# Kernel tuning notes

Hardware: AMD Instinct MI355X
Metric: run time of the kernel (lower is better)

The kernel has to match this reference:

```python
import math
import jax, jax.numpy as jnp
from jax import lax

D_MODEL = 1024
BATCH = 16
SEQ = 2048
DEPTH = 4

GRID_W = 64
CTX_LEN = 256
N_EVEN = (DEPTH + 1) // 2
N_ODD = DEPTH // 2
EPS = 1e-6
CHUNK = 128
D_A = D_MODEL
A_GROUPS = 8
A_GROUP_DIM = D_A // A_GROUPS
D_B = D_MODEL
HYENA_ORDER = 2
SHORT_CONV = 3
FILTER_EMB = 33
FILTER_BANDS = (FILTER_EMB - 1) // 2
FILTER_HIDDEN = 64
DECAY_TARGET = 1e-2
FAST_DECAY_PCT = 0.3
SLOW_DECAY_PCT = 1.5
MIN_DECAY = math.log(DECAY_TARGET) / SLOW_DECAY_PCT
MAX_DECAY = math.log(DECAY_TARGET) / FAST_DECAY_PCT
D_IN_EVEN = 2 * D_A + (HYENA_ORDER + 1) * D_B
HEAD_DIM = 128
N_HEADS = D_MODEL // HEAD_DIM
N_KV_HEADS = 2
GQA_GROUP = N_HEADS // N_KV_HEADS
Q_BLOCK = 128
ROPE_THETA = 10000.0
D_QKV = (N_HEADS + 2 * N_KV_HEADS) * HEAD_DIM
D_FF = ((8 * D_MODEL + 3 * 256 - 1) // (3 * 256)) * 256


def rmsnorm(x, g):
    xf = x.astype(jnp.float32)
    y = xf * lax.rsqrt(jnp.mean(xf * xf, axis=-1, keepdims=True) + EPS)
    return (y * g.astype(jnp.float32)).astype(x.dtype)


def layernorm(x, g, b):
    xf = x.astype(jnp.float32)
    mu = jnp.mean(xf, axis=-1, keepdims=True)
    var = jnp.mean(jnp.square(xf - mu), axis=-1, keepdims=True)
    y = (xf - mu) * lax.rsqrt(var + 1e-5)
    return (y * g.astype(jnp.float32) + b.astype(jnp.float32)).astype(x.dtype)


def adaln(cond, w_mod, b_mod):
    return jnp.split(jax.nn.silu(cond) @ w_mod + b_mod, 6, axis=-1)


def modulate(x, g, shift, scale):
    return rmsnorm(x, g) * (1 + scale) + shift


def swiglu(h, w_gu, w_down):
    gate, up = jnp.split(h @ w_gu, 2, axis=-1)
    return (jax.nn.silu(gate) * up) @ w_down


def axial_rope_tables(n):
    rows = n // GRID_W
    row = jnp.repeat(jnp.arange(rows), GRID_W).astype(jnp.float32)
    col = jnp.tile(jnp.arange(GRID_W), rows).astype(jnp.float32)
    half = HEAD_DIM // 2
    inv = ROPE_THETA ** (-jnp.arange(0, half, 2, dtype=jnp.float32) / half)
    ang = jnp.concatenate([row[:, None] * inv, col[:, None] * inv], axis=-1)
    return jnp.cos(ang), jnp.sin(ang)


def apply_rope(x, cos, sin):
    shape = (x.shape[1],) + (1,) * (x.ndim - 3) + (cos.shape[-1],)
    cs, sn = cos.reshape(shape), sin.reshape(shape)
    x1, x2 = jnp.split(x, 2, axis=-1)
    return jnp.concatenate([x1 * cs - x2 * sn, x2 * cs + x1 * sn], axis=-1)


def hyena_filter_freqs(n, w1, b1, w2, b2, w3, freq):
    f32 = jnp.float32
    t = jnp.linspace(0.0, 1.0, n, dtype=f32)[:, None]
    w = (2.0 * math.pi / n) * jnp.arange(n, dtype=f32)[:, None]
    bands = jnp.linspace(1e-4, FILTER_BANDS - 1, FILTER_BANDS, dtype=f32)[None, :]
    ang = bands * w
    z = jnp.concatenate([t, jnp.cos(ang), -jnp.sin(ang)], axis=-1)
    freq = freq.astype(f32)
    hid = jnp.sin(freq[0] * (z @ w1.astype(f32) + b1.astype(f32)))
    hid = jnp.sin(freq[1] * (hid @ w2.astype(f32) + b2.astype(f32)))
    h = (hid @ w3.astype(f32)).reshape(n, 2, HYENA_ORDER, D_B)
    deltas = jnp.abs(jnp.linspace(MIN_DECAY, MAX_DECAY, D_B, dtype=f32))
    h = h * jnp.exp(-t[:, :, None, None] * deltas)
    h_circ = jnp.concatenate(
        [h[:, 0], jnp.zeros((1, HYENA_ORDER, D_B), f32), h[:0:-1, 1]], axis=0)
    h_circ = h_circ / jnp.sum(jnp.abs(h_circ), axis=0, keepdims=True)
    return jnp.fft.rfft(h_circ, axis=0)


def bidir_long_conv(z, h_freq, skip):
    n = z.shape[1]
    zf = z.astype(jnp.float32)
    y = jnp.fft.irfft(jnp.fft.rfft(zf, n=2 * n, axis=1) * h_freq, n=2 * n, axis=1)[:, :n]
    return (y + zf * skip.astype(jnp.float32)).astype(z.dtype)


def centred_short_conv(z, w, b):
    n = z.shape[1]
    pad = SHORT_CONV // 2
    zp = jnp.pad(z, ((0, 0), (pad, pad), (0, 0)))
    return sum(zp[:, k:k + n] * w[k] for k in range(SHORT_CONV)) + b


def gmlp_hyena_mixer(h, h_freq, w_in, ln_g, ln_b, w_s, b_s, conv_w, conv_b, skip, w_out):
    bsz, n, _ = h.shape
    proj = h @ w_in
    u, v = jnp.split(jax.nn.gelu(proj[..., :2 * D_A], approximate=False), 2, axis=-1)
    v = layernorm(v, ln_g, ln_b).reshape(bsz, n // CHUNK, CHUNK, A_GROUPS, A_GROUP_DIM)
    sv = jnp.einsum('gpq,bkqgc->bkpgc', w_s, v) + b_s.T[None, None, :, :, None]
    y_a = u * sv.reshape(bsz, n, D_A)
    hb = centred_short_conv(proj[..., 2 * D_A:], conv_w, conv_b)
    vb, x1, x2 = jnp.split(hb, 3, axis=-1)
    z = x1 * bidir_long_conv(vb, h_freq[:, 0], skip[0])
    z = x2 * bidir_long_conv(z, h_freq[:, 1], skip[1])
    return jnp.concatenate([y_a, z], axis=-1) @ w_out


def gqa_block(q, k, v):
    s = jnp.einsum('bqkgd,bskd->bkgqs', q, k) * (HEAD_DIM ** -0.5)
    p = jax.nn.softmax(s, axis=-1)
    return jnp.einsum('bkgqs,bskd->bqkgd', p, v)


def attention_mixer(h_lat, h_ctx, w_qkv, q_g, k_g, w_o, cos, sin, need_ctx_out):
    def project(h, with_q):
        bsz, n, _ = h.shape
        nq = N_HEADS * HEAD_DIM
        nk = N_KV_HEADS * HEAD_DIM
        w = w_qkv if with_q else w_qkv[:, nq:]
        qkv = h @ w
        off = nq if with_q else 0
        k = rmsnorm(qkv[..., off:off + nk].reshape(bsz, n, N_KV_HEADS, HEAD_DIM), k_g).astype(jnp.float32)
        v = qkv[..., off + nk:].reshape(bsz, n, N_KV_HEADS, HEAD_DIM).astype(jnp.float32)
        q = None
        if with_q:
            q = rmsnorm(qkv[..., :nq].reshape(bsz, n, N_KV_HEADS, GQA_GROUP, HEAD_DIM), q_g).astype(jnp.float32)
        return q, k, v

    bsz, n, _ = h_lat.shape
    q_l, k_l, v_l = project(h_lat, True)
    q_l, k_l = apply_rope(q_l, cos, sin), apply_rope(k_l, cos, sin)
    q_c, k_c, v_c = project(h_ctx, need_ctx_out)
    k_all = jnp.concatenate([k_c, k_l], axis=1)
    v_all = jnp.concatenate([v_c, v_l], axis=1)
    n_blk = n // Q_BLOCK
    q_blocks = q_l.reshape(bsz, n_blk, Q_BLOCK, N_KV_HEADS, GQA_GROUP, HEAD_DIM).swapaxes(0, 1)
    o_l = lax.map(lambda qb: gqa_block(qb, k_all, v_all), q_blocks)
    o_l = o_l.swapaxes(0, 1).reshape(bsz, n, N_HEADS * HEAD_DIM).astype(h_lat.dtype) @ w_o
    o_c = None
    if need_ctx_out:
        n_c = h_ctx.shape[1]
        o_c = gqa_block(q_c, k_c, v_c).reshape(bsz, n_c, N_HEADS * HEAD_DIM).astype(h_ctx.dtype) @ w_o
    return o_l, o_c


def setup_inputs(seed: int = 0) -> dict:
    key = jax.random.key(seed)
    ks = iter(jax.random.split(key, 40))
    f32 = jnp.float32

    def nrm(shape, scale):
        return jax.random.normal(next(ks), shape, f32) * scale

    def gain(shape):
        return 1.0 + nrm(shape, 0.01)

    return {
        'x': nrm((BATCH, SEQ, D_MODEL), 1.0),
        'c': nrm((BATCH, D_MODEL), 1.0),
        'ctx': nrm((BATCH, CTX_LEN, D_MODEL), 1.0),
        'c_ctx': nrm((D_MODEL,), 1.0),
        'mod_w': nrm((DEPTH, D_MODEL, 6 * D_MODEL), 0.5 * D_MODEL ** -0.5),
        'mod_b': nrm((DEPTH, 6 * D_MODEL), 0.01),
        'norm1_g': gain((DEPTH, D_MODEL)),
        'norm2_g': gain((DEPTH, D_MODEL)),
        'ffn_w_gu': nrm((DEPTH, D_MODEL, 2 * D_FF), D_MODEL ** -0.5),
        'ffn_w_down': nrm((DEPTH, D_FF, D_MODEL), D_FF ** -0.5),
        'even_w_in': nrm((N_EVEN, D_MODEL, D_IN_EVEN), D_MODEL ** -0.5),
        'gmlp_ln_g': gain((N_EVEN, D_A)),
        'gmlp_ln_b': nrm((N_EVEN, D_A), 0.01),
        'gmlp_w_s': nrm((N_EVEN, A_GROUPS, CHUNK, CHUNK), CHUNK ** -0.5),
        'gmlp_b_s': gain((N_EVEN, A_GROUPS, CHUNK)),
        'hyena_conv_w': nrm((N_EVEN, SHORT_CONV, (HYENA_ORDER + 1) * D_B), SHORT_CONV ** -0.5),
        'hyena_conv_b': nrm((N_EVEN, (HYENA_ORDER + 1) * D_B), 0.01),
        'hyena_f_w1': nrm((N_EVEN, FILTER_EMB, FILTER_HIDDEN), FILTER_EMB ** -0.5),
        'hyena_f_b1': nrm((N_EVEN, FILTER_HIDDEN), 0.1),
        'hyena_f_w2': nrm((N_EVEN, FILTER_HIDDEN, FILTER_HIDDEN), FILTER_HIDDEN ** -0.5),
        'hyena_f_b2': nrm((N_EVEN, FILTER_HIDDEN), 0.1),
        'hyena_f_w3': nrm((N_EVEN, FILTER_HIDDEN, 2 * HYENA_ORDER * D_B), FILTER_HIDDEN ** -0.5),
        'hyena_freq': gain((N_EVEN, 2, FILTER_HIDDEN)),
        'hyena_skip': nrm((N_EVEN, HYENA_ORDER, D_B), 0.1),
        'even_w_out': nrm((N_EVEN, D_A + D_B, D_MODEL), (D_A + D_B) ** -0.5),
        'attn_w_qkv': nrm((N_ODD, D_MODEL, D_QKV), D_MODEL ** -0.5),
        'attn_q_g': gain((N_ODD, HEAD_DIM)),
        'attn_k_g': gain((N_ODD, HEAD_DIM)),
        'attn_w_o': nrm((N_ODD, N_HEADS * HEAD_DIM, D_MODEL), (N_HEADS * HEAD_DIM) ** -0.5),
        'final_g': gain((D_MODEL,)),
    }


def reference(x, c, ctx, c_ctx, mod_w, mod_b, norm1_g, norm2_g, ffn_w_gu, ffn_w_down,
              even_w_in, gmlp_ln_g, gmlp_ln_b, gmlp_w_s, gmlp_b_s, hyena_conv_w, hyena_conv_b,
              hyena_f_w1, hyena_f_b1, hyena_f_w2, hyena_f_b2, hyena_f_w3, hyena_freq, hyena_skip,
              even_w_out, attn_w_qkv, attn_q_g, attn_k_g, attn_w_o, final_g):
    n = x.shape[1]
    n_ctx = ctx.shape[1]
    cos, sin = axial_rope_tables(n)
    for layer in range(DEPTH):
        last = layer == DEPTH - 1
        is_even = layer % 2 == 0
        ctx_needed = (not last) or (not is_even)
        sh1, sc1, g1, sh2, sc2, g2 = adaln(c[:, None, :], mod_w[layer], mod_b[layer])
        h = modulate(x, norm1_g[layer], sh1, sc1)
        if ctx_needed:
            csh1, csc1, cg1, csh2, csc2, cg2 = adaln(c_ctx, mod_w[layer], mod_b[layer])
            hc = modulate(ctx, norm1_g[layer], csh1, csc1)
        if is_even:
            i = layer // 2
            filt = (hyena_f_w1[i], hyena_f_b1[i], hyena_f_w2[i], hyena_f_b2[i], hyena_f_w3[i], hyena_freq[i])
            prm = (even_w_in[i], gmlp_ln_g[i], gmlp_ln_b[i], gmlp_w_s[i], gmlp_b_s[i],
                   hyena_conv_w[i], hyena_conv_b[i], hyena_skip[i], even_w_out[i])
            y = gmlp_hyena_mixer(h, hyena_filter_freqs(n, *filt), *prm)
            yc = gmlp_hyena_mixer(hc, hyena_filter_freqs(n_ctx, *filt), *prm) if not last else None
        else:
            j = layer // 2
            y, yc = attention_mixer(h, hc, attn_w_qkv[j], attn_q_g[j], attn_k_g[j], attn_w_o[j],
                                    cos, sin, not last)
        x = x + g1 * y
        x = x + g2 * swiglu(modulate(x, norm2_g[layer], sh2, sc2), ffn_w_gu[layer], ffn_w_down[layer])
        if not last:
            ctx = ctx + cg1 * yc
            ctx = ctx + cg2 * swiglu(modulate(ctx, norm2_g[layer], csh2, csc2),
                                     ffn_w_gu[layer], ffn_w_down[layer])
    return rmsnorm(x, final_g)
```

## Files before the change

### kernel.hip

```cpp
#include <hip/hip_runtime.h>
#include <hip/hip_cooperative_groups.h>
#include <hip/hip_bf16.h>
#include <cstdio>
#include <cstdint>
namespace cg = cooperative_groups;

constexpr int DM = 1024, NB = 16, SEQ = 2048, CTXL = 256;
constexpr int NLAT = NB * SEQ, NCTX = NB * CTXL, NTOK = NLAT + NCTX;
constexpr int DFF = 2816, DIN = 5120, DQKV = 1536, SKV = CTXL + SEQ;
constexpr int MODW = 6 * DM;

__device__ __forceinline__ int OTID() { int t = threadIdx.x; asm volatile("" : "+v"(t)); return t; }
__device__ __forceinline__ int OBID() { int t = blockIdx.x; asm volatile("" : "+s"(t)); return t; }

namespace pg8 {
#define PG8_LAS __attribute__((address_space(3)))
typedef unsigned short bf16_t;
typedef short bf16x8 __attribute__((ext_vector_type(8)));
typedef float f32x4 __attribute__((ext_vector_type(4)));
typedef unsigned u32x4 __attribute__((ext_vector_type(4)));
constexpr int BM = 256, BK = 64, HALF = 128, HTB = HALF * BK * 2  , STAGE_BYTES = 8 * HTB, NXCD = 8, WGM = 4;

__host__ __device__ __forceinline__ int lds_byte(int r, int c) { const int st = (r >> 4) * 2 + (c >> 5), rr = r & 15, cc = c & 31, ob = rr * 64 + cc * 2; return st * 1024 + (ob ^ (((ob >> 9) & 1) << 5)); }
__host__ __device__ __forceinline__ void stage_rc(int b, int& R, int& C) { const int st = b / 1024, sb = b % 1024, swz = sb ^ (((sb >> 9) & 1) << 5); R = (st >> 1) * 16 + swz / 64; C = (st & 1) * 32 + (swz % 64) / 2; }
__host__ __device__ __forceinline__ int perm32(int rho) { const int n = rho >> 4, i = rho & 15; return 8 * (i >> 2) + 4 * n + (i & 3); }

struct Unit { int pm, pn; };
struct Gemm { const bf16_t* A; const bf16_t* Bt; int M, N, K; };

struct StaticOrder {
    int nM, nN, nwg, G, c;
    __host__ __device__ void init(int M, int N, int G_, int c_) { nM = M / BM; nN = N / BM; nwg = nM * nN; G = G_; c = c_; }
    __host__ __device__ bool next(int i, Unit& u) const {
        const long L = (long)i * G + c; if (L >= nwg) return false;
        int wgid = (int)L; { const int q = nwg / NXCD, r = nwg % NXCD, xcd = wgid % NXCD, off = wgid / NXCD; wgid = (xcd < r ? xcd * (q + 1) : r * (q + 1) + (xcd - r) * q) + off; }
        const int nig = WGM * nN, gid = wgid / nig, fm = gid * WGM, gsz = (nM - fm) < WGM ? (nM - fm) : WGM;
        u.pm = fm + ((wgid % nig) % gsz); u.pn = (wgid % nig) / gsz; return true;
    }
    __device__ __forceinline__ void a_ready(const Unit&) const {}
    __device__ __forceinline__ void done(const Unit&) const {}
};

__device__ __forceinline__ unsigned cvt_pk_bf16(float lo, float hi) { unsigned r; asm volatile("v_cvt_pk_bf16_f32 %0, %1, %2" : "=v"(r) : "v"(lo), "v"(hi)); return r; }
typedef float f32x2 __attribute__((ext_vector_type(2)));
__device__ __forceinline__ f32x2 gelu_pk(f32x2 v) {
    const f32x2 av = __builtin_elementwise_abs(v), d = av * 0.2316418882f + 1.0f;
    f32x2 t; t.x = __builtin_amdgcn_rcpf(d.x); t.y = __builtin_amdgcn_rcpf(d.y);
    f32x2 q = t * 0.5307027145f + (-0.7265760135f); q = q * t + 0.7107068705f; q = q * t + (-0.142248368f); q = q * t + 0.127414796f; q = q * t;
    const f32x2 s = (v * v) * (-0.72134752044f);
    f32x2 e; e.x = __builtin_amdgcn_exp2f(s.x); e.y = __builtin_amdgcn_exp2f(s.y);
    const f32x2 m = v * (q * e), r = v - m;
    f32x2 o; o.x = v.x < 0.f ? m.x : r.x; o.y = v.y < 0.f ? m.y : r.y; return o;
}
#define PG8_GAS __attribute__((address_space(1)))
__device__ __forceinline__ unsigned short f2bf_rne(float f) { unsigned u = __builtin_bit_cast(unsigned, f); return (unsigned short)((u + 0x7fffu + ((u >> 16) & 1u)) >> 16); }

__device__ __forceinline__ void rows_rinv(float (&rinv)[2][4], const float* ssq, int row0  , int fq) {
    f32x4 p[2][4];
#pragma unroll
    for (int ai = 0; ai < 2; ++ai)
#pragma unroll
        for (int m = 0; m < 4; ++m) p[ai][m] = *(const PG8_GAS f32x4*)(ssq + (size_t)(row0 + ai * HALF + m * 16) * 16 + 4 * fq);
#pragma unroll
    for (int ai = 0; ai < 2; ++ai)
#pragma unroll
        for (int m = 0; m < 4; ++m) { float s = (p[ai][m][0] + p[ai][m][1]) + (p[ai][m][2] + p[ai][m][3]); s += __shfl_xor(s, 16); s += __shfl_xor(s, 32); rinv[ai][m] = rsqrtf(s * (1.f / 1024.f) + 1e-6f); }
}
struct EpiE1 {
    static constexpr bool PERM = true, AFTER_DRAIN = false;
    bf16_t* UV; float* vst; bf16_t* pt_lat; bf16_t* pt_ctx; const float* ssq; const float* bias;
    __device__ __forceinline__ void operator()(const f32x4 (&acc)[2][2][4][2], const Unit& u, int wr, int wc, int fr_, int fq) const {
        int fr = fr_; asm volatile("" : "+v"(fr));
        const float* bp = bias + (size_t)(u.pm < 128 ? (u.pm >> 3) : 16) * 5120 + u.pn * BM + wc * 32 + 8 * fq;
        f32x4 bv[2][2];
#pragma unroll
        for (int bj = 0; bj < 2; ++bj)
#pragma unroll
            for (int n = 0; n < 2; ++n) bv[bj][n] = *(const PG8_GAS f32x4*)(bp + bj * HALF + 4 * n);
        float rv[2][4]; rows_rinv(rv, ssq, u.pm * BM + wr * 64 + fr, fq);
        if (u.pn < 8) {
            const int col0 = u.pn * BM + wc * 32 + 8 * fq;
            const bool isv = u.pn >= 4;
#pragma unroll
            for (int ai = 0; ai < 2; ++ai)
#pragma unroll
                for (int m = 0; m < 4; ++m) {
                    const int row = u.pm * BM + ai * HALF + wr * 64 + m * 16 + fr;
                    const float rinv = rv[ai][m];
                    float s = 0.f, q = 0.f;
#pragma unroll
                    for (int bj = 0; bj < 2; ++bj) {
                        const f32x4 v0 = acc[ai][bj][m][0] * rinv + bv[bj][0], v1 = acc[ai][bj][m][1] * rinv + bv[bj][1];
                        const f32x2 a = gelu_pk((f32x2){v0[0], v0[1]}), b = gelu_pk((f32x2){v0[2], v0[3]}), c = gelu_pk((f32x2){v1[0], v1[1]}), d = gelu_pk((f32x2){v1[2], v1[3]});
                        s += (a.x + a.y) + (b.x + b.y) + (c.x + c.y) + (d.x + d.y);
                        q += (a.x * a.x + a.y * a.y) + (b.x * b.x + b.y * b.y) + (c.x * c.x + c.y * c.y) + (d.x * d.x + d.y * d.y);
                        u32x4 w; w.x = cvt_pk_bf16(a.x, a.y); w.y = cvt_pk_bf16(b.x, b.y); w.z = cvt_pk_bf16(c.x, c.y); w.w = cvt_pk_bf16(d.x, d.y);
                        *(PG8_GAS u32x4*)(UV + (size_t)row * 2048 + col0 + bj * HALF) = w;
                    }
                    if (isv) {
                        s += __shfl_xor(s, 16); s += __shfl_xor(s, 32); q += __shfl_xor(q, 16); q += __shfl_xor(q, 32);
                        if (fq == 0) { f32x2 o; o.x = s; o.y = q; *(PG8_GAS f32x2*)(vst + ((size_t)row * 16 + (u.pn - 4) * 4 + wc) * 2) = o; }
                    }
                }
        } else {
            const int hc0 = (u.pn - 8) * BM + wc * 32 + 8 * fq;
            const bool isctx = u.pm >= 128;
            const int b = isctx ? u.pm - 128 : (u.pm >> 3), t0 = isctx ? 0 : (u.pm & 7) * 256, nseq = isctx ? 256 : 2048;
            bf16_t* base = (isctx ? pt_ctx : pt_lat) + (size_t)b * 3072 * nseq;
#pragma unroll
            for (int ai = 0; ai < 2; ++ai)
#pragma unroll
                for (int m = 0; m < 4; ++m) {
                    const int t = t0 + ai * HALF + wr * 64 + m * 16 + fr;
                    const float rinv = rv[ai][m];
                    const bool odd = (fr & 1) != 0;
#pragma unroll
// ... 601 lines not shown
            outp[(size_t)rr * N + n0 + cc] = sacc;
        }
        __syncthreads();
    }
}
__device__ __forceinline__ void xs_pass(ArgsP a, const float* xlat, const float* xctx, const float* g, const float* mods_l, int scoff, int wb, int nb) {
    const int lane = OTID() & 63, gw = wb * 8 + (OTID() >> 6), NGW = nb * 8;
    bf16_t* hm = (bf16_t*)(WSP(a) + WS_HMOD); float* ssq = (float*)(WSP(a) + WS_SSQ);
    for (int row0 = gw * 2; row0 < NTOK; row0 += NGW * 2) {
        f32x4 v[2][4];
#pragma unroll
        for (int q = 0; q < 2; ++q) { const int row = row0 + q; const float* xr = row < NLAT ? xlat + (size_t)row * 1024 : xctx + (size_t)(row - NLAT) * 1024;
#pragma unroll
            for (int j = 0; j < 4; ++j) v[q][j] = *(const f32x4*)(xr + 4 * lane + 256 * j); }
#pragma unroll
        for (int q = 0; q < 2; ++q) {
            const int row = row0 + q; const float* md = mods_l + (size_t)(row < NLAT ? (row >> 11) : 16) * MODW;
            float s = 0.f;
#pragma unroll
            for (int j = 0; j < 4; ++j) s += (v[q][j].x * v[q][j].x + v[q][j].y * v[q][j].y) + (v[q][j].z * v[q][j].z + v[q][j].w * v[q][j].w);
            s = wave_sum(s);
            if (lane < 16) ssq[(size_t)row * 16 + lane] = lane == 0 ? s : 0.f;
#pragma unroll
            for (int j = 0; j < 4; ++j) {
                const int c = 4 * lane + 256 * j;
                const f32x4 gg = *(const f32x4*)(g + c), sc = *(const f32x4*)(md + scoff + c);
                const f32x4 o = v[q][j] * gg * (sc + 1.f);
                u32x2 w; w.x = pk2(o.x, o.y); w.y = pk2(o.z, o.w);
                *(u32x2*)(hm + (size_t)row * 1024 + c) = w;
            }
        }
    }
}

__device__ __forceinline__ void norm_pass(ArgsP a, const float* xlat, const float* xctx, const float* g, const float* mods_l, int shoff, int scoff, int nrows) {
    const int lane = OTID() & 63, gw = OBID() * 8 + (OTID() >> 6), NGW = gridDim.x * 8;
    bf16_t* hm = (bf16_t*)(WSP(a) + WS_HMOD);
    for (int row = gw; row < nrows; row += NGW) {
        const float* xr = row < NLAT ? xlat + (size_t)row * 1024 : xctx + (size_t)(row - NLAT) * 1024;
        const float* md = mods_l + (size_t)(row < NLAT ? (row >> 11) : 16) * MODW;
        f32x4 v[4]; float s = 0.f;
#pragma unroll
        for (int j = 0; j < 4; ++j) { v[j] = *(const f32x4*)(xr + 4 * lane + 256 * j); s += (v[j].x * v[j].x + v[j].y * v[j].y) + (v[j].z * v[j].z + v[j].w * v[j].w); }
        const float rinv = rsqrtf(wave_sum(s) * (1.f / 1024.f) + 1e-6f);
#pragma unroll
        for (int j = 0; j < 4; ++j) {
            const int c = 4 * lane + 256 * j;
            const f32x4 gg = *(const f32x4*)(g + c), sc = *(const f32x4*)(md + scoff + c), sh = *(const f32x4*)(md + shoff + c);
            const f32x4 o = (v[j] * rinv) * gg * (sc + 1.f) + sh;
            u32x2 w; w.x = pk2(o.x, o.y); w.y = pk2(o.z, o.w);
            *(u32x2*)(hm + (size_t)row * 1024 + c) = w;
        }
    }
}
__device__ __forceinline__ void final_norm(ArgsP a) {
    const int lane = OTID() & 63, gw = OBID() * 8 + (OTID() >> 6), NGW = gridDim.x * 8;
    GAS float* outp = (GAS float*)a->out; const GAS float* fg = (const GAS float*)a->in[I_FG];
    for (int row0 = gw * 2; row0 < NLAT; row0 += NGW * 2) {
        f32x4 v[2][4];
#pragma unroll
        for (int q = 0; q < 2; ++q)
#pragma unroll
            for (int j = 0; j < 4; ++j) v[q][j] = *(const GAS f32x4*)(outp + (size_t)(row0 + q) * 1024 + 4 * lane + 256 * j);
#pragma unroll
        for (int q = 0; q < 2; ++q) {
            float s = 0.f;
#pragma unroll
            for (int j = 0; j < 4; ++j) s += (v[q][j].x * v[q][j].x + v[q][j].y * v[q][j].y) + (v[q][j].z * v[q][j].z + v[q][j].w * v[q][j].w);
            const float rinv = rsqrtf(wave_sum(s) * (1.f / 1024.f) + 1e-6f);
#pragma unroll
            for (int j = 0; j < 4; ++j) { const int c = 4 * lane + 256 * j; const f32x4 gg = *(const GAS f32x4*)(fg + c); *(GAS f32x4*)(outp + (size_t)(row0 + q) * 1024 + c) = (v[q][j] * rinv) * gg; }
        }
    }
}

template <int N_SEQ>
__device__ __forceinline__ void filt_out(ArgsP a, const float (&acc)[64], int colb, int chunk, int t, float tt, bool valid, int tid, int lane, int wave, float* inL, float* red) {
    const int dir = colb >> 11, order = (colb >> 10) & 1, c0 = colb & 1023;
    bf16_t* EF = (bf16_t*)(WSP(a) + (N_SEQ == 2048 ? WS_EF_LAT : WS_EF_CTX));
    float* SP = (float*)(WSP(a) + (N_SEQ == 2048 ? WS_SP_LAT : WS_SP_CTX));
    const bool use = valid && !(dir == 1 && t == 0);
    const int e = dir == 0 ? N_SEQ - t : N_SEQ + t;
    constexpr float MIN_DECAY = -3.0701134573253946f, MAX_DECAY = -15.350567286626973f;
#pragma unroll
    for (int j = 0; j < 64; ++j) {
        const int c = c0 + j;
        const float delta = fabsf(MIN_DECAY + (float)c * ((MAX_DECAY - MIN_DECAY) / 1023.f));
        const float val = acc[j] * __expf(-tt * delta);
        bf16_t* ep = EF + ((size_t)(order * 1024 + c)) * (2 * N_SEQ);
        if (use) ((GAS bf16_t*)ep)[e] = pg8::f2bf_rne(val);
        if (valid && dir == 0 && t == 0) ((GAS bf16_t*)ep)[0] = 0;
        inL[j * 512 + tid] = use ? fabsf(val) : 0.f;
    }
    __syncthreads();
    {
        float sacc = 0.f;
#pragma unroll 8
        for (int k = 0; k < 64; ++k) sacc += inL[lane * 512 + wave * 64 + ((k + lane) & 63)];
        red[wave * 64 + lane] = sacc;
    }
    __syncthreads();
    if (tid < 64) { float s = 0.f;
#pragma unroll
        for (int w = 0; w < 8; ++w) s += red[w * 64 + tid];
        SP[chunk * 4096 + colb + tid] = s; }
    __syncthreads();
}
template <int N_SEQ>
__device__ __forceinline__ void filt_unit(ArgsP a, unsigned char* lds, int li, int chunk, int cb) {
    const int tid = OTID(), lane = tid & 63, wave = tid >> 6;
    float* inL = (float*)lds; float* Wl = (float*)(lds + 131072); float* vec = (float*)(lds + 147456); float* red = (float*)(lds + 148480);
    const float* w1 = AIN(I_FW1) + (size_t)li * 33 * 64; const float* w2 = AIN(I_FW2) + (size_t)li * 64 * 64; const float* w3 = AIN(I_FW3) + (size_t)li * 64 * 4096;
    const int t = chunk * 512 + tid; const bool valid = t < N_SEQ;
    const float tt = (float)t / (float)(N_SEQ - 1);
    const float wv = (6.283185307179586f / (float)N_SEQ) * (float)t;
    inL[tid] = tt;
#pragma unroll
    for (int j = 0; j < 16; ++j) { const float band = 1e-4f + (float)j * ((15.f - 1e-4f) / 15.f); const float ang = band * wv; inL[(1 + j) * 512 + tid] = __cosf(ang); inL[(17 + j) * 512 + tid] = -__sinf(ang); }
    for (int i = tid; i < 33 * 64; i += 512) Wl[i] = w1[i];
    if (tid < 64) { vec[tid] = AIN(I_FB1)[li * 64 + tid]; vec[64 + tid] = AIN(I_FB2)[li * 64 + tid]; vec[128 + tid] = AIN(I_FFREQ)[(li * 2 + 0) * 64 + tid]; vec[192 + tid] = AIN(I_FFREQ)[(li * 2 + 1) * 64 + tid]; }
    __syncthreads();
    float acc[64];
#pragma unroll
    for (int m = 0; m < 64; ++m) acc[m] = vec[m];
    for (int k = 0; k < 33; ++k) { const float x = inL[k * 512 + tid];
#pragma unroll
        for (int m4 = 0; m4 < 16; ++m4) { const f32x4 w = *(const f32x4*)(Wl + k * 64 + 4 * m4); acc[4 * m4] += x * w.x; acc[4 * m4 + 1] += x * w.y; acc[4 * m4 + 2] += x * w.z; acc[4 * m4 + 3] += x * w.w; } }
    __syncthreads();
#pragma unroll
    for (int m = 0; m < 64; ++m) inL[m * 512 + tid] = __sinf(vec[128 + m] * acc[m]);
    for (int i = tid; i < 64 * 64; i += 512) Wl[i] = w2[i];
    __syncthreads();
#pragma unroll
    for (int m = 0; m < 64; ++m) acc[m] = vec[64 + m];
    for (int k = 0; k < 64; ++k) { const float x = inL[k * 512 + tid];
#pragma unroll
        for (int m4 = 0; m4 < 16; ++m4) { const f32x4 w = *(const f32x4*)(Wl + k * 64 + 4 * m4); acc[4 * m4] += x * w.x; acc[4 * m4 + 1] += x * w.y; acc[4 * m4 + 2] += x * w.z; acc[4 * m4 + 3] += x * w.w; } }
    __syncthreads();
#pragma unroll
    for (int m = 0; m < 64; ++m) inL[m * 512 + tid] = __sinf(vec[192 + m] * acc[m]);
    for (int i = tid; i < 64 * 64; i += 512) Wl[i] = w3[(size_t)(i >> 6) * 4096 + cb * 128 + (i & 63)];
    __syncthreads();
#pragma unroll
    for (int m = 0; m < 64; ++m) acc[m] = 0.f;
    for (int k = 0; k < 64; ++k) { const float x = inL[k * 512 + tid];
#pragma unroll
        for (int m4 = 0; m4 < 16; ++m4) { const f32x4 w = *(const f32x4*)(Wl + k * 64 + 4 * m4); acc[4 * m4] += x * w.x; acc[4 * m4 + 1] += x * w.y; acc[4 * m4 + 2] += x * w.z; acc[4 * m4 + 3] += x * w.w; } }
    __syncthreads();
    for (int i = tid; i < 64 * 64; i += 512) Wl[i] = w3[(size_t)(i >> 6) * 4096 + cb * 128 + 64 + (i & 63)];
    __syncthreads();
    float acc2[64];
#pragma unroll
    for (int m = 0; m < 64; ++m) acc2[m] = 0.f;
    for (int k = 0; k < 64; ++k) { const float x = inL[k * 512 + tid];
#pragma unroll
        for (int m4 = 0; m4 < 16; ++m4) { const f32x4 w = *(const f32x4*)(Wl + k * 64 + 4 * m4); acc2[4 * m4] += x * w.x; acc2[4 * m4 + 1] += x * w.y; acc2[4 * m4 + 2] += x * w.z; acc2[4 * m4 + 3] += x * w.w; } }
    __syncthreads();
    filt_out<N_SEQ>(a, acc, cb * 128, chunk, t, tt, valid, tid, lane, wave, inL, red);
    filt_out<N_SEQ>(a, acc2, cb * 128 + 64, chunk, t, tt, valid, tid, lane, wave, inL, red);
}
__device__ __forceinline__ void filt_phase(ArgsP a, unsigned char* lds, int li, int wb, int nb, int u_lo = 0, int u_hi = 128 + 32) {
    for (int u = u_lo + wb; u < u_hi; u += nb) {
        if (u < 128) filt_unit<2048>(a, lds, li, u >> 5, u & 31); else filt_unit<256>(a, lds, li, 0, u - 128);
    }
}

__device__ __forceinline__ void gate_unit(ArgsP a, unsigned char* lds, int li, int unit, bf16_t* dstb, int dld) {
    const int tid = OTID(), lane = tid & 63, wave = tid >> 6;
    const int g = unit & 7, ch = unit >> 3;
    const int R0 = ch < 256 ? ch * 128 : NLAT + (ch - 256) * 128;
    bf16_t* UV = (bf16_t*)(WSP(a) + WS_BIG); const float* vst = (const float*)(WSP(a) + WS_VST);
    float* st = (float*)lds; bf16_t* vnT = (bf16_t*)(lds + 1024); constexpr int VLD = 136;
    const int i16 = lane & 15, kg = lane >> 4;
    f32x4 sp[8];
    if (tid < 128) {
// ... 149 lines not shown
        u32x4 raw[NCH]; unsigned short hp[NCH], hn[NCH];
#pragma unroll
        for (int q = 0; q < NCH; ++q) {
            const int ch = tid + NTH * q; const int b = ch / (N_SEQ / 8), tq = (ch % (N_SEQ / 8)) * 8;
            const bf16_t* src = PT + ((size_t)(b * 3072 + c)) * N_SEQ;
            const GAS bf16_t* sg_ = (const GAS bf16_t*)src; raw[q] = *(const GAS u32x4*)(src + tq); hp[q] = sg_[tq > 0 ? tq - 1 : 0]; hn[q] = sg_[tq + 8 < N_SEQ ? tq + 8 : N_SEQ - 1];
        }
#pragma unroll
        for (int q = 0; q < NCH; ++q) {
            const int ch = tid + NTH * q; const int b = ch / (N_SEQ / 8), tq = (ch % (N_SEQ / 8)) * 8;
            const float prev = tq > 0 ? bf2f(hp[q]) : 0.f, next = tq + 8 < N_SEQ ? bf2f(hn[q]) : 0.f;
            float o[8]; conv8(o, raw[q], prev, next, w0, w1, w2, bb);
            u32x4 w; w.x = pk2(o[0], o[1]); w.y = pk2(o[2], o[3]); w.z = pk2(o[4], o[5]); w.w = pk2(o[6], o[7]);
            *(LAS u32x4*)(Zt + b * ZROW + tq * 2) = w;
        }
    }
    float invS[2];
#pragma unroll
    for (int o = 0; o < 2; ++o) { float s = 0.f;
        for (int chn = 0; chn < (N_SEQ == 2048 ? 4 : 1); ++chn) s += ((const GAS float*)SP)[chn * 4096 + o * 1024 + c] + ((const GAS float*)SP)[chn * 4096 + 2048 + o * 1024 + c];
        invS[o] = 1.f / s; }
    const float skip0 = AIN(I_SKIP)[(li * 2 + 0) * 1024 + c], skip1 = AIN(I_SKIP)[(li * 2 + 1) * 1024 + c];
    __syncthreads();
    const int b = lane & 15, g = lane >> 4;
    const LAS unsigned char* zrow = Zt + b * ZROW;
    u32x4 z1p[NPASS][4];
    {
        const int col = 1024 + c; const float w0 = cw[col], w1 = cw[3072 + col], w2 = cw[2 * 3072 + col], bb = cbv[col];
        const bf16_t* xsrc = PT + ((size_t)(b * 3072 + col)) * N_SEQ;
#pragma unroll
        for (int ps = 0; ps < NPASS; ++ps) {
            const int t0 = (wave + WPG * ps) * 128;
            if (t0 < N_SEQ) { const HyX hx = hy_load<N_SEQ>(xsrc, t0 + 32 * g); f32x4 acc[8]; toeplitz_block<N_SEQ>(acc, Zt, E0, t0, lane); hy_epi<N_SEQ>(z1p[ps], acc, hx, zrow, t0 + 32 * g, w0, w1, w2, bb, invS[0], skip0); }
        }
    }
    __syncthreads();
#pragma unroll
    for (int ps = 0; ps < NPASS; ++ps) { const int t0 = (wave + WPG * ps) * 128;
        if (t0 < N_SEQ) {
#pragma unroll
            for (int j = 0; j < 4; ++j) *(LAS u32x4*)(Zt + b * ZROW + (t0 + 32 * g + 8 * j) * 2) = z1p[ps][j]; } }
    __syncthreads();
    {
        const int col = 2048 + c; const float w0 = cw[col], w1 = cw[3072 + col], w2 = cw[2 * 3072 + col], bb = cbv[col];
        const bf16_t* xsrc = PT + ((size_t)(b * 3072 + col)) * N_SEQ;
        bf16_t* zdst = Z2 + ((size_t)(b * 1024 + c)) * N_SEQ;
#pragma unroll
        for (int ps = 0; ps < NPASS; ++ps) {
            const int t0 = (wave + WPG * ps) * 128;
            if (t0 < N_SEQ) { const HyX hx = hy_load<N_SEQ>(xsrc, t0 + 32 * g); f32x4 acc[8]; toeplitz_block<N_SEQ>(acc, Zt, E0 + EB, t0, lane); u32x4 zo[4]; hy_epi<N_SEQ>(zo, acc, hx, zrow, t0 + 32 * g, w0, w1, w2, bb, invS[1], skip1);
#pragma unroll
                for (int j = 0; j < 4; ++j) *(GAS u32x4*)(zdst + t0 + 32 * g + 8 * j) = zo[j]; }
        }
    }
    __syncthreads();
}

__device__ __forceinline__ void z2_transpose(ArgsP a, unsigned char* lds) {
    const int lane = OTID() & 63, wave = OTID() >> 6, gw = OBID() * 8 + wave, NGW = gridDim.x * 8;
    unsigned* tl = (unsigned*)(lds + wave * 8704);
    bf16_t* cat = (bf16_t*)(WSP(a) + WS_BIG);
    constexpr int NT_LAT = 16 * 16 * 32, NT_CTX = 16 * 16 * 4;
    for (int it = gw; it < NT_LAT + NT_CTX; it += NGW) {
        int b, cbk, tbk, nseq; const bf16_t* src; size_t rowbase;
        if (it < NT_LAT) { b = it / (16 * 32); cbk = (it / 32) % 16; tbk = it % 32; nseq = 2048; src = (const bf16_t*)(WSP(a) + WS_HMOD); rowbase = (size_t)b * 2048; }
        else { const int i2 = it - NT_LAT; b = i2 / (16 * 4); cbk = (i2 / 4) % 16; tbk = i2 % 4; nseq = 256; src = (const bf16_t*)(WSP(a) + WS_Z2T_CTX); rowbase = (size_t)NLAT + (size_t)b * 256; }
        const bf16_t* sp = src + ((size_t)(b * 1024 + cbk * 64)) * nseq + tbk * 64;
#pragma unroll
        for (int i = 0; i < 8; ++i) { const int cr = 8 * i + (lane >> 3), chk = lane & 7; const u32x4 v = *(const GAS u32x4*)(sp + (size_t)cr * nseq + chk * 8);
            unsigned* d = tl + cr * 33 + chk * 4; d[0] = v.x; d[1] = v.y; d[2] = v.z; d[3] = v.w; }
        asm volatile("s_waitcnt lgkmcnt(0)" ::: "memory");
        const unsigned short* ts = (const unsigned short*)tl;
#pragma unroll
        for (int i = 0; i < 8; ++i) { const int tr = 8 * i + (lane >> 3), chk = lane & 7;
            unsigned short e[8];
#pragma unroll
            for (int k = 0; k < 8; ++k) e[k] = ts[(chk * 8 + k) * 66 + tr];
            u32x4 w; w.x = e[0] | ((unsigned)e[1] << 16); w.y = e[2] | ((unsigned)e[3] << 16); w.z = e[4] | ((unsigned)e[5] << 16); w.w = e[6] | ((unsigned)e[7] << 16);
            *(GAS u32x4*)(cat + (rowbase + tbk * 64 + tr) * 2048 + 1024 + cbk * 64 + chk * 8) = w; }
        asm volatile("s_waitcnt lgkmcnt(0)" ::: "memory");
    }
}

__device__ __forceinline__ void qk_prep(ArgsP a, int j) {
    const int lane = OTID() & 63, gw = OBID() * 8 + (OTID() >> 6), NGW = gridDim.x * 8;
    bf16_t* Kb = (bf16_t*)(WSP(a) + WS_K);
    const int d0 = 2 * lane;
    const f32x2 kg = *(const f32x2*)(AIN(I_KG) + j * 128 + d0);
    const int i0 = d0 & 63;
    const float inv0 = exp2f(-(float)(i0 & 31) * (13.287712379549449f / 32.f)), inv1 = exp2f(-(float)((i0 + 1) & 31) * (13.287712379549449f / 32.f));
    const bool second = lane >= 32;
    for (int tok0 = gw * 4; tok0 < NTOK; tok0 += NGW * 4) {
        unsigned raw[4][2]; unsigned* kp[4];
#pragma unroll
        for (int q = 0; q < 4; ++q) { const int tok = tok0 + q;
            const int kvrow = tok < NLAT ? (tok >> 11) * SKV + CTXL + (tok & 2047) : ((tok - NLAT) >> 8) * SKV + ((tok - NLAT) & 255);
            kp[q] = (unsigned*)(Kb + (size_t)kvrow * 256) + lane; raw[q][0] = kp[q][0]; raw[q][1] = kp[q][64]; }
#pragma unroll
        for (int q = 0; q < 4; ++q) { const int tok = tok0 + q;
            float cs0 = 1.f, sn0 = 0.f, cs1 = 1.f, sn1 = 0.f;
            if (tok < NLAT) { const int t = tok & 2047; const float pos = (i0 < 32) ? (float)(t >> 6) : (float)(t & 63);
                cs0 = __cosf(pos * inv0); sn0 = __sinf(pos * inv0); cs1 = __cosf(pos * inv1); sn1 = __sinf(pos * inv1); }
            if (!second) { sn0 = -sn0; sn1 = -sn1; }
#pragma unroll
            for (int h = 0; h < 2; ++h) {
                float v0 = bflo(raw[q][h]), v1 = bfhi(raw[q][h]);
                const float rinv = rsqrtf(wave_sum(v0 * v0 + v1 * v1) * (1.f / 128.f) + 1e-6f);
                v0 *= rinv * kg.x; v1 *= rinv * kg.y;
                const float p0 = __shfl_xor(v0, 32), p1 = __shfl_xor(v1, 32);
                kp[q][h * 64] = pk2(v0 * cs0 + p0 * sn0, v1 * cs1 + p1 * sn1);
            }
        }
    }
}

#define RLX_AGENT __ATOMIC_RELAXED, __HIP_MEMORY_SCOPE_AGENT
constexpr size_t WS_BAR = 0x1D0000;
#define XB_TMO      128
#define XB_XCNT(j)  (256  + 64 * (j))
#define XB_XSUB(j)  (1280 + 64 * (j))
#define XB_XGEN(j)  (2304 + 64 * (j))
#define XB_TOP      3328
#define XB_TOPGEN   3392
#define XCD_BAR_WORDS 3456
#define XB_SPIN_CAP (1u << 18)

__device__ __forceinline__ unsigned xb_ld(unsigned* p)              { return __hip_atomic_load(p, __ATOMIC_RELAXED, __HIP_MEMORY_SCOPE_AGENT); }
__device__ __forceinline__ unsigned xb_add(unsigned* p, unsigned v) { return __hip_atomic_fetch_add(p, v, __ATOMIC_RELAXED, __HIP_MEMORY_SCOPE_AGENT); }
__device__ __forceinline__ unsigned xb_xcc_id() { return (unsigned)__builtin_amdgcn_s_getreg((3 << 11) | 20) & 0xFu; }
#define XB_SPIN(cond, bar) do { unsigned _sp = 0; while (cond) { __builtin_amdgcn_s_sleep(1); \
    if ((++_sp & 255u) == 0u) { if (xb_ld(&(bar)[XB_TMO])) break; if (_sp > XB_SPIN_CAP) { atomicAdd(&(bar)[XB_TMO], 1u); break; } } } } while (0)

struct XcdBarrier {
    unsigned* bar; unsigned x;
    volatile LAS unsigned* st;
};

__device__ __forceinline__ XcdBarrier xcd_barrier_post(unsigned* bar, volatile LAS unsigned* st) {
    XcdBarrier b; b.bar = bar; b.x = xb_xcc_id(); b.st = st;
    if (threadIdx.x == 0) (void)xb_add(&bar[XB_XCNT(b.x)], 1u);
    return b;
}
__device__ __forceinline__ void xcd_barrier_complete(unsigned* bar, unsigned x, unsigned& nloc, unsigned& nx) {
    const unsigned G = gridDim.x * gridDim.y * gridDim.z;
    unsigned sum, cnt, mine, sp = 0u;
    for (;;) {
        sum = 0u; cnt = 0u; mine = 0u;
#pragma unroll
        for (unsigned j = 0; j < 16; ++j) { const unsigned c = xb_ld(&bar[XB_XCNT(j)]); sum += c; cnt += (c > 0u) ? 1u : 0u; mine = (j == x) ? c : mine; }
        if (sum == G) break;
        __builtin_amdgcn_s_sleep(1);
        if ((++sp & 255u) == 0u) { if (xb_ld(&bar[XB_TMO])) break; if (sp > XB_SPIN_CAP) { atomicAdd(&bar[XB_TMO], 1u); break; } }
    }
    nloc = mine > 0u ? mine : 1u; nx = cnt > 0u ? cnt : 1u;
}

__device__ __forceinline__ void xcd_barrier(const XcdBarrier& b) {
    asm volatile("s_waitcnt vmcnt(0)" ::: "memory");
    __syncthreads();
    if (threadIdx.x == 0) {
        unsigned* bar = b.bar;
        __builtin_amdgcn_s_waitcnt(0);
        unsigned nloc = b.st[0], nx = b.st[1];
        if (nloc == 0u) { xcd_barrier_complete(bar, b.x, nloc, nx); b.st[0] = nloc; b.st[1] = nx; }
        const unsigned old = xb_add(&bar[XB_XSUB(b.x)], 1u);
        const unsigned gen = old / nloc;
        if (old + 1u == (gen + 1u) * nloc) {
            __builtin_amdgcn_fence(__ATOMIC_RELEASE, "agent");
            asm volatile("s_waitcnt vmcnt(0)" ::: "memory");
            const unsigned og = xb_add(&bar[XB_TOP], 1u);
            const unsigned tg = og / nx;
            if (og + 1u == (tg + 1u) * nx) xb_add(&bar[XB_TOPGEN], 1u);
            else XB_SPIN(xb_ld(&bar[XB_TOPGEN]) == tg, bar);
            __builtin_amdgcn_fence(__ATOMIC_ACQUIRE, "agent");
            xb_add(&bar[XB_XGEN(b.x)], 1u);
            asm volatile("s_waitcnt vmcnt(0)" ::: "memory");
        } else {
            XB_SPIN(xb_ld(&bar[XB_XGEN(b.x)]) == gen, bar);
            __builtin_amdgcn_fence(__ATOMIC_ACQUIRE, "agent");
            asm volatile("s_waitcnt vmcnt(0)" ::: "memory");
        }
    }
    __syncthreads();
}

struct LayerCtx { const float* mods_l; const float* xin_lat; const float* xin_ctx; float* xctx; bf16_t* hmod; float* dum_lat; float* dum_ctx; int Mres; bool last; };
__device__ __forceinline__ LayerCtx mk_ctx(ArgsP a, int l) {
    LayerCtx c; unsigned char* ws = WSP(a);
    c.mods_l = (const float*)(ws + WS_MODS) + (size_t)l * 17 * MODW;
    c.xctx = (float*)(ws + WS_XCTX); c.hmod = (bf16_t*)(ws + WS_HMOD);
    c.xin_lat = l == 0 ? AIN(I_X) : AOUT; c.xin_ctx = l == 0 ? AIN(I_CTX) : c.xctx;
    c.dum_lat = (float*)(ws + 328 * MiB); c.dum_ctx = (float*)(ws + 456 * MiB);
    c.last = l == 3; c.Mres = c.last ? NLAT : NTOK;
    return c;
}
#ifndef DUPMASK
#define DUPMASK 0
#endif
__global__ void __launch_bounds__(512, 2) mega_fwd(Args kargs) {
    extern __shared__ __attribute__((aligned(16))) unsigned char lds[];
    cg::grid_group grid = cg::this_grid();
    ArgsP a0 = (ArgsP)__builtin_amdgcn_kernarg_segment_ptr();
    int ph = 0;
    const int lo = kargs.ph_lo, hi = kargs.ph_hi;
    volatile LAS unsigned* bst = (volatile LAS unsigned*)((LAS unsigned char*)lds + (LDS_BYTES - 16));
    if (threadIdx.x == 0) { bst[0] = 0u; bst[1] = 0u; }
    __syncthreads();
    const XcdBarrier xbar = xcd_barrier_post((unsigned*)(kargs.ws + WS_BAR), bst);
    if (lo < 0) grid.sync();
#define PH_BEGIN(bit) if (ph >= lo && ph < hi) { ArgsP a = a0; asm volatile("" : "+s"(a)); int L = l; asm volatile("" : "+s"(L)); const LayerCtx c = mk_ctx(a, L); \
        LAS unsigned char* ldsl = (LAS unsigned char*)lds; const int G = gridDim.x, bx = OBID(); (void)c; (void)ldsl; (void)G; (void)bx; \
        for (int rep = ((DUPMASK >> (bit)) & 1) ? 0 : 1; rep < 2; ++rep) {
#define PH_END   if (ph + 1 < hi || rep == 0) xcd_barrier(xbar); } } ++ph;

    int l = 0;
    PH_BEGIN(11)
        if (bx < 96 || G < 192) phase_mods(a, lds);
        { const bool sp = G >= 192; const int wb = sp ? bx - 96 : bx, nb = sp ? G - 96 : G; if (wb >= 0) { __syncthreads(); cvt_mix(a, lds, 0, wb, nb); __syncthreads(); filt_phase(a, lds, 0, wb, nb); } }
    PH_END

    PH_BEGIN(0)
        bias_phase(a, lds);
        if (G > 140) {
            const int nvw = 140 + 3 * (G - 140);
            if (bx < 140) xs_pass(a, AIN(I_X), AIN(I_CTX), AIN(I_N1G), c.mods_l, 1024, bx, nvw);
            else for (int q = 0; q < 3; ++q) xs_pass(a, AIN(I_X), AIN(I_CTX), AIN(I_N1G), c.mods_l, 1024, 140 + 3 * (bx - 140) + q, nvw);
        } else xs_pass(a, AIN(I_X), AIN(I_CTX), AIN(I_N1G), c.mods_l, 1024, bx, G);
    PH_END
#pragma unroll 1
    for (l = 0; l < 4; ++l) {
        if ((l & 1) == 0) {
            PH_BEGIN(2)
                pg8::Gemm gm{c.hmod, (const bf16_t*)(WSP(a) + WS_WMIX), NTOK, DIN, 1024}; pg8::StaticOrder S; S.init(NTOK, DIN, G, bx);
                pg8::EpiE1 E{(bf16_t*)(WSP(a) + WS_BIG), (float*)(WSP(a) + WS_VST), (bf16_t*)(WSP(a) + WS_PT_LAT), (bf16_t*)(WSP(a) + WS_PT_CTX), (const float*)(WSP(a) + WS_SSQ), (const float*)(WSP(a) + WS_BIAS) + (size_t)17 * bias_pairbase(L)};
                pg8::gemm_phase<pg8::EpiE1, pg8::StaticOrder, true, true>(ldsl, gm, S, E);
            PH_END
            PH_BEGIN(3)
                const int li = L >> 1;
                if (rep == 1) { for (int ch = bx; ch < 1024; ch += G) hyena_job<2048, 1>(a, ldsl, li, ch);
                    for (int ch = bx; ch < 256; ch += G) hyena_job<256, 4>(a, ldsl, li, ch); }
                for (int u = bx; u < 288 * 8; u += G) gate_unit(a, lds, li, u, rep == 1 ? (bf16_t*)(WSP(a) + WS_BIG) : c.hmod, rep == 1 ? 2048 : 1024);
            PH_END
            PH_BEGIN(4)
                z2_transpose(a, lds);
            PH_END
        } else {
            PH_BEGIN(6)
                pg8::Gemm gm{c.hmod, (const bf16_t*)(WSP(a) + WS_WMIX), NTOK, DQKV, 1024}; pg8::StaticOrder S; S.init(NTOK, DQKV, G, bx);
                pg8::EpiQKV E{(bf16_t*)(WSP(a) + WS_Q), (bf16_t*)(WSP(a) + WS_K), (bf16_t*)(WSP(a) + WS_V), (const float*)(WSP(a) + WS_SSQ), (const float*)(WSP(a) + WS_BIAS) + (size_t)17 * bias_pairbase(L)};
                pg8::gemm_phase<pg8::EpiQKV, pg8::StaticOrder, true, true>(ldsl, gm, S, E);
            PH_END
            PH_BEGIN(7)
                qk_prep(a, L >> 1);
            PH_END
            PH_BEGIN(8)
                const att::bf16* Q = (const att::bf16*)(WSP(a) + WS_Q); const att::bf16* Kb = (const att::bf16*)(WSP(a) + WS_K); const att::bf16* Vb = (const att::bf16*)(WSP(a) + WS_V); att::bf16* O = (att::bf16*)(WSP(a) + WS_O);
                const int nun = c.last ? 1024 : 1024 + 128;
                const int vbx = (G % 8 == 0) ? (bx % 8) * (G / 8) + bx / 8 : bx;
                for (int u = vbx; u < nun; u += G) {
                    const bool isl = u < 1024; const int v = u - 1024;
                    const int h = isl ? (u >> 3) & 7 : v & 7, b = isl ? u >> 6 : v >> 3;
                    const size_t r0 = isl ? (size_t)b * 2048 + (u & 7) * 256 : (size_t)NLAT + (size_t)b * 256;
                    const size_t kv0 = (size_t)b * SKV * 256 + (h >> 2) * 128;
                    att::attn_dense_body<att::bf16>(Q + r0 * 1024 + h * 128, Kb + kv0, Vb + kv0, O + r0 * 1024 + h * 128, isl ? SKV : CTXL, (char*)lds, AIN(I_QG) + (L >> 1) * 128, isl ? (u & 7) * 256 : -1);
                    __syncthreads();
                }
            PH_END
        }
        PH_BEGIN(5)
            const bool ev = (L & 1) == 0;
            pg8::Gemm gm{(const bf16_t*)(WSP(a) + (ev ? WS_BIG : WS_O)), (const bf16_t*)(WSP(a) + WS_WMIX2), c.Mres, 1024, ev ? 2048 : 1024}; pg8::StaticOrder S; S.init(c.Mres, 1024, G, bx);
            pg8::EpiRes E{c.xin_lat, c.xin_ctx, rep == 0 ? c.dum_lat : AOUT, rep == 0 ? c.dum_ctx : c.xctx, c.mods_l + 2048, AIN(I_N2G) + L * 1024, c.mods_l + 4096, c.hmod, (float*)(WSP(a) + WS_SSQ)};
            pg8::gemm_phase<pg8::EpiRes, pg8::StaticOrder, true, true>(ldsl, gm, S, E);
            if (rep == 1) { const int rem = ((c.Mres / 256) * 4) % G, wb = rem ? bx - rem : bx, nb = rem ? G - rem : G;
                if (wb >= 0) { __syncthreads(); cvt_ffn(a, lds, L, wb, nb); } }
        PH_END
        PH_BEGIN(9)
            pg8::Gemm gm{c.hmod, (const bf16_t*)(WSP(a) + WS_WGU), c.Mres, 2 * DFF, 1024}; pg8::StaticOrder S; S.init(c.Mres, 2 * DFF, G, bx);
            pg8::EpiSwiGLU E{(bf16_t*)(WSP(a) + WS_BIG), (const float*)(WSP(a) + WS_SSQ), (const float*)(WSP(a) + WS_BIAS) + (size_t)17 * (bias_pairbase(L) + mix_n(L))};
            pg8::gemm_phase<pg8::EpiSwiGLU, pg8::StaticOrder, true, true>(ldsl, gm, S, E);
        PH_END
        PH_BEGIN(10)
            pg8::Gemm gm{(const bf16_t*)(WSP(a) + WS_BIG), (const bf16_t*)(WSP(a) + WS_WDN), c.Mres, 1024, DFF}; pg8::StaticOrder S; S.init(c.Mres, 1024, G, bx);
            pg8::EpiRes E{AOUT, c.xctx, rep == 0 ? c.dum_lat : AOUT, rep == 0 ? c.dum_ctx : c.xctx, c.mods_l + 5120, c.last ? (const float*)nullptr : AIN(I_N1G) + (L + 1) * 1024, c.mods_l + 17 * MODW + 1024, c.hmod, (float*)(WSP(a) + WS_SSQ)};
            pg8::gemm_phase<pg8::EpiRes, pg8::StaticOrder, true, true>(ldsl, gm, S, E);
            if (rep == 1 && !c.last) { const int rem = ((c.Mres / 256) * 4) % G, wb = rem ? bx - rem : bx, nb = rem ? G - rem : G;
                if (wb >= 0) { __syncthreads(); cvt_mix(a, lds, L + 1, wb, nb); if (L < 2) { __syncthreads(); filt_phase(a, lds, 1, wb, nb, L == 0 ? 0 : 80, L == 0 ? 80 : 160); } } }
        PH_END
    }
    PH_BEGIN(12)
        final_norm(a);
    PH_END
#undef PH_BEGIN
#undef PH_END
}
constexpr int N_PHASES = 2 + 4 * 6 + 1;

extern "C" void kernel_launch(void* const* d_in, const int* in_sizes, int n_in, void* d_out, int out_size, void* d_ws, size_t ws_size, hipStream_t stream) {
    static int grid = 0;
    if (grid == 0) {
        if (n_in != 30 || out_size != NLAT * DM || ws_size < WS_END) { fprintf(stderr, "kernel_launch: unexpected shapes: n_in %d out %d ws %zu (need %zu)\n", n_in, out_size, ws_size, (size_t)WS_END); grid = -1; return; }
        int dev = 0, cus = 0, per_cu = 0;
        hipGetDevice(&dev); hipDeviceGetAttribute(&cus, hipDeviceAttributeMultiprocessorCount, dev);
        if (hipFuncSetAttribute((const void*)mega_fwd, hipFuncAttributeMaxDynamicSharedMemorySize, LDS_BYTES) != hipSuccess) { fprintf(stderr, "kernel_launch: hipFuncSetAttribute failed\n"); grid = -1; return; }
        if (hipOccupancyMaxActiveBlocksPerMultiprocessor(&per_cu, (const void*)mega_fwd, 512, LDS_BYTES) != hipSuccess || per_cu < 1) { fprintf(stderr, "kernel_launch: occupancy query says %d\n", per_cu); per_cu = 1; }
        (void)hipGetLastError();
        grid = cus * 1;
        fprintf(stderr, "kernel_launch: cus %d per_cu %d grid %d ws %zu\n", cus, per_cu, grid, ws_size);
    }
    if (grid < 0) return;
    Args a{};
    for (int i = 0; i < 30; ++i) a.in[i] = (const float*)d_in[i];
    a.out = (float*)d_out; a.ws = (unsigned char*)d_ws; a.ph_lo = 0; a.ph_hi = N_PHASES;
    if (hipMemsetAsync((char*)d_ws + WS_BAR, 0, 16384, stream) != hipSuccess) { fprintf(stderr, "kernel_launch: memset failed\n"); return; }
    void* args[] = {&a};
    hipError_t e = hipLaunchCooperativeKernel((const void*)mega_fwd, dim3(grid), dim3(512), args, LDS_BYTES, stream);
    if (e != hipSuccess) fprintf(stderr, "kernel_launch: cooperative launch failed: %s\n", hipGetErrorString(e));
}
```

Measured before the change: 6.746 ms.

## Fuse K rotary prep with its producing QKV tiles and drop intervening grid barrier

The K-head RMSnorm/rotary prep no longer runs as a grid-strided pass after a global barrier. Each workgroup now processes exactly the K tiles (pn==4) it produced in the QKV GEMM, so the barrier between the QKV GEMM and K prep is removed and replaced by a local vmcnt wait plus __syncthreads. This relies on the same workgroup-to-tile mapping and on each block seeing its own global writes. The change also strength-reduces the filter-output store pointer inside an unrolled loop and force-inlines the tile scheduler.

```diff
diff --git a/kernel.hip b/kernel.hip
--- a/kernel.hip
+++ b/kernel.hip
@@ -30,8 +30,8 @@
 
 struct StaticOrder {
     int nM, nN, nwg, G, c;
-    __host__ __device__ void init(int M, int N, int G_, int c_) { nM = M / BM; nN = N / BM; nwg = nM * nN; G = G_; c = c_; }
-    __host__ __device__ bool next(int i, Unit& u) const {
+    __host__ __device__ __forceinline__ void init(int M, int N, int G_, int c_) { nM = M / BM; nN = N / BM; nwg = nM * nN; G = G_; c = c_; }
+    __host__ __device__ __forceinline__ bool next(int i, Unit& u) const {
         const long L = (long)i * G + c; if (L >= nwg) return false;
         int wgid = (int)L; { const int q = nwg / NXCD, r = nwg % NXCD, xcd = wgid % NXCD, off = wgid / NXCD; wgid = (xcd < r ? xcd * (q + 1) : r * (q + 1) + (xcd - r) * q) + off; }
         const int nig = WGM * nN, gid = wgid / nig, fm = gid * WGM, gsz = (nM - fm) < WGM ? (nM - fm) : WGM;
@@ -799,15 +799,16 @@
     const bool use = valid && !(dir == 1 && t == 0);
     const int e = dir == 0 ? N_SEQ - t : N_SEQ + t;
     constexpr float MIN_DECAY = -3.0701134573253946f, MAX_DECAY = -15.350567286626973f;
+    GAS bf16_t* ep = (GAS bf16_t*)EF + ((size_t)(order * 1024 + c0)) * (2 * N_SEQ);
 #pragma unroll
     for (int j = 0; j < 64; ++j) {
         const int c = c0 + j;
         const float delta = fabsf(MIN_DECAY + (float)c * ((MAX_DECAY - MIN_DECAY) / 1023.f));
         const float val = acc[j] * __expf(-tt * delta);
-        bf16_t* ep = EF + ((size_t)(order * 1024 + c)) * (2 * N_SEQ);
-        if (use) ((GAS bf16_t*)ep)[e] = pg8::f2bf_rne(val);
-        if (valid && dir == 0 && t == 0) ((GAS bf16_t*)ep)[0] = 0;
+        if (use) ep[e] = pg8::f2bf_rne(val);
+        if (valid && dir == 0 && t == 0) ep[0] = 0;
         inL[j * 512 + tid] = use ? fabsf(val) : 0.f;
+        ep += 2 * N_SEQ; asm volatile("" : "+v"(ep));
     }
     __syncthreads();
     {
@@ -1123,24 +1124,23 @@
     }
 }
 
-__device__ __forceinline__ void qk_prep(ArgsP a, int j) {
-    const int lane = OTID() & 63, gw = OBID() * 8 + (OTID() >> 6), NGW = gridDim.x * 8;
+__device__ __forceinline__ void kprep_unit(ArgsP a, int j, int pm) {
+    const int lane = OTID() & 63, wave = OTID() >> 6;
     bf16_t* Kb = (bf16_t*)(WSP(a) + WS_K);
     const int d0 = 2 * lane;
-    const f32x2 kg = *(const f32x2*)(AIN(I_KG) + j * 128 + d0);
+    const f32x2 kg = *(const GAS f32x2*)(AIN(I_KG) + j * 128 + d0);
     const int i0 = d0 & 63;
     const float inv0 = exp2f(-(float)(i0 & 31) * (13.287712379549449f / 32.f)), inv1 = exp2f(-(float)((i0 + 1) & 31) * (13.287712379549449f / 32.f));
-    const bool second = lane >= 32;
-    for (int tok0 = gw * 4; tok0 < NTOK; tok0 += NGW * 4) {
-        unsigned raw[4][2]; unsigned* kp[4];
-#pragma unroll
-        for (int q = 0; q < 4; ++q) { const int tok = tok0 + q;
-            const int kvrow = tok < NLAT ? (tok >> 11) * SKV + CTXL + (tok & 2047) : ((tok - NLAT) >> 8) * SKV + ((tok - NLAT) & 255);
-            kp[q] = (unsigned*)(Kb + (size_t)kvrow * 256) + lane; raw[q][0] = kp[q][0]; raw[q][1] = kp[q][64]; }
-#pragma unroll
-        for (int q = 0; q < 4; ++q) { const int tok = tok0 + q;
+    const bool second = lane >= 32, lat = pm < 128;
+    const int kvrow0 = lat ? (pm >> 3) * SKV + CTXL + (pm & 7) * 256 : (pm - 128) * SKV, t0 = lat ? (pm & 7) * 256 : 0;
+    for (int r0 = wave * 4; r0 < 256; r0 += 32) {
+        unsigned raw[4][2]; GAS unsigned* kp[4];
+#pragma unroll
+        for (int q = 0; q < 4; ++q) { kp[q] = (GAS unsigned*)(Kb + (size_t)(kvrow0 + r0 + q) * 256) + lane; raw[q][0] = kp[q][0]; raw[q][1] = kp[q][64]; }
+#pragma unroll
+        for (int q = 0; q < 4; ++q) {
             float cs0 = 1.f, sn0 = 0.f, cs1 = 1.f, sn1 = 0.f;
-            if (tok < NLAT) { const int t = tok & 2047; const float pos = (i0 < 32) ? (float)(t >> 6) : (float)(t & 63);
+            if (lat) { const int t = t0 + r0 + q; const float pos = (i0 < 32) ? (float)(t >> 6) : (float)(t & 63);
                 cs0 = __cosf(pos * inv0); sn0 = __sinf(pos * inv0); cs1 = __cosf(pos * inv1); sn1 = __sinf(pos * inv1); }
             if (!second) { sn0 = -sn0; sn1 = -sn1; }
 #pragma unroll
@@ -1253,6 +1253,7 @@
         LAS unsigned char* ldsl = (LAS unsigned char*)lds; const int G = gridDim.x, bx = OBID(); (void)c; (void)ldsl; (void)G; (void)bx; \
         for (int rep = ((DUPMASK >> (bit)) & 1) ? 0 : 1; rep < 2; ++rep) {
 #define PH_END   if (ph + 1 < hi || rep == 0) xcd_barrier(xbar); } } ++ph;
+#define PH_END_NB } } ++ph;
 
     int l = 0;
     PH_BEGIN(11)
@@ -1290,9 +1291,10 @@
                 pg8::Gemm gm{c.hmod, (const bf16_t*)(WSP(a) + WS_WMIX), NTOK, DQKV, 1024}; pg8::StaticOrder S; S.init(NTOK, DQKV, G, bx);
                 pg8::EpiQKV E{(bf16_t*)(WSP(a) + WS_Q), (bf16_t*)(WSP(a) + WS_K), (bf16_t*)(WSP(a) + WS_V), (const float*)(WSP(a) + WS_SSQ), (const float*)(WSP(a) + WS_BIAS) + (size_t)17 * bias_pairbase(L)};
                 pg8::gemm_phase<pg8::EpiQKV, pg8::StaticOrder, true, true>(ldsl, gm, S, E);
-            PH_END
+            PH_END_NB
             PH_BEGIN(7)
-                qk_prep(a, L >> 1);
+                asm volatile("s_waitcnt vmcnt(0)" ::: "memory"); __syncthreads();
+                { pg8::StaticOrder S2; S2.init(NTOK, DQKV, G, bx); pg8::Unit ku; for (int i = 0; S2.next(i, ku); ++i) if (ku.pn == 4) kprep_unit(a, L >> 1, ku.pm); }
             PH_END
             PH_BEGIN(8)
                 const att::bf16* Q = (const att::bf16*)(WSP(a) + WS_Q); const att::bf16* Kb = (const att::bf16*)(WSP(a) + WS_K); const att::bf16* Vb = (const att::bf16*)(WSP(a) + WS_V); att::bf16* O = (att::bf16*)(WSP(a) + WS_O);
@@ -1334,6 +1336,7 @@
     PH_END
 #undef PH_BEGIN
 #undef PH_END
+#undef PH_END_NB
 }
 constexpr int N_PHASES = 2 + 4 * 6 + 1;
 
```

New measurement: 6.742 ms. Within noise of the previous version (-0.1%).
